# Kernel tuning notes

Measured on AMD Instinct MI355X. Metric: run time of the kernel, lower is better.

The kernel has to match this reference:

```python
"""Two layers of a conditioned hybrid decoder (parallel RG-LRU + chunked GLA branches merged by
learned sigmoid gates, then a SwiGLU FFN), for a prompt group and a sample group that share weights.

Inputs:
  x_prompt (BATCH, SEQ, D_MODEL), x_sample (DEC_BATCH, DEC_SEQ, D_MODEL)
  c_prompt (BATCH, D_MODEL), c_sample (DEC_BATCH, D_MODEL)   per-sequence conditioning vectors
  state_conv (DEPTH, DEC_BATCH, CONV_W-1, D_RNN)   last pre-conv rows of the RG-LRU branch
  state_lru  (DEPTH, DEC_BATCH, D_RNN)             RG-LRU hidden state
  state_gla  (DEPTH, DEC_BATCH, GLA_HEADS, GLA_DK, GLA_DV)  GLA matrix state
  weights stacked with a leading DEPTH axis, plus final_g (D_MODEL,)
Output tuple:
  (y_prompt (BATCH, SEQ, D_MODEL),
   y_sample (DEC_BATCH, DEC_SEQ, D_MODEL),
   new_conv_prompt (DEPTH, BATCH, CONV_W-1, D_RNN),
   new_lru_prompt  (DEPTH, BATCH, D_RNN),
   new_gla_prompt  (DEPTH, BATCH, GLA_HEADS, GLA_DK, GLA_DV),
   new_conv_sample (DEPTH, DEC_BATCH, CONV_W-1, D_RNN),
   new_lru_sample  (DEPTH, DEC_BATCH, D_RNN),
   new_gla_sample  (DEPTH, DEC_BATCH, GLA_HEADS, GLA_DK, GLA_DV))
"""
import jax, jax.numpy as jnp
from jax import lax
import numpy as np

D_MODEL = 1024
BATCH = 8
SEQ = 2048
DEPTH = 2
DEC_BATCH = 128
DEC_SEQ = 4

LRU_BW = 128
D_RNN = (4 * D_MODEL // 3) // LRU_BW * LRU_BW
LRU_BLOCKS = D_RNN // LRU_BW
CONV_W = 4
LRU_C = 8.0
GLA_HEADS = 4
GLA_DK_TOTAL = D_MODEL // 2
GLA_DV_TOTAL = D_MODEL
GLA_DK = GLA_DK_TOTAL // GLA_HEADS
GLA_DV = GLA_DV_TOTAL // GLA_HEADS
GLA_RANK = 16
GLA_TAU = 16.0
GLA_CHUNK = 16
D_FF = ((8 * D_MODEL // 3 + 255) // 256) * 256
EPS = 1e-6
IN_SIZES = (D_RNN, D_RNN, GLA_DK_TOTAL, GLA_DK_TOTAL, GLA_DV_TOTAL, GLA_DV_TOTAL, GLA_RANK, D_MODEL, D_MODEL)
N_IN = sum(IN_SIZES)


def _rmsnorm(x, g):
    xf = x.astype(jnp.float32)
    return xf * lax.rsqrt(jnp.mean(xf * xf, axis=-1, keepdims=True) + EPS) * g.astype(jnp.float32)


def _lin_combine(e1, e2):
    a1, b1 = e1
    a2, b2 = e2
    return a1 * a2, a2 * b1 + b2


def _causal_conv(u, buf, w, b):
    xa = jnp.concatenate([buf.astype(jnp.float32), u], axis=1)
    T = u.shape[1]
    out = b.astype(jnp.float32)
    for i in range(CONV_W):
        out = out + xa[:, i:i + T] * w[i].astype(jnp.float32)
    return out, xa[:, -(CONV_W - 1):]


def _rg_lru(xc, h0, wa, ba, wx, bx, lam):
    B, T, _ = xc.shape
    xb = xc.reshape(B, T, LRU_BLOCKS, LRU_BW)
    r = jax.nn.sigmoid(jnp.einsum('btnw,nwv->btnv', xb, wa.astype(jnp.float32)).reshape(B, T, D_RNN) + ba)
    i = jax.nn.sigmoid(jnp.einsum('btnw,nwv->btnv', xb, wx.astype(jnp.float32)).reshape(B, T, D_RNN) + bx)
    log_a = -LRU_C * jax.nn.softplus(-lam.astype(jnp.float32)) * r
    a = jnp.exp(log_a)
    b = jnp.sqrt(-jnp.expm1(2.0 * log_a)) * (i * xc)
    b = b.at[:, 0].add(a[:, 0] * h0.astype(jnp.float32))
    _, h = lax.associative_scan(_lin_combine, (a, b), axis=1)
    return h, h[:, -1]


def _gla_chunked(q, k, v, g, S0):
    B, T, H, K = q.shape
    V = v.shape[-1]
    C = min(GLA_CHUNK, T)
    n = -(-T // C)
    pad = n * C - T

    def blocks(z):
        z = jnp.pad(z, ((0, 0), (0, pad), (0, 0), (0, 0)))
        return z.reshape(B, n, C, H, z.shape[-1]).transpose(1, 0, 3, 2, 4)

    mask = jnp.tril(jnp.ones((C, C), dtype=bool))[:, :, None]

    def step(S, inp):
        qc, kc, vc, gc = inp
        bc = jnp.cumsum(gc, axis=2)
        decay = jnp.exp(jnp.where(mask, bc[:, :, :, None, :] - bc[:, :, None, :, :], -jnp.inf))
        att = jnp.einsum('bhik,bhjk,bhijk->bhij', qc, kc, decay)
        o = jnp.einsum('bhij,bhjv->bhiv', att, vc) + jnp.einsum('bhik,bhkv->bhiv', qc * jnp.exp(bc), S)
        b_last = bc[:, :, -1:, :]
        S = jnp.exp(b_last[:, :, 0, :])[..., None] * S + jnp.einsum('bhjk,bhjv->bhkv', kc * jnp.exp(b_last - bc), vc)
        return S, o

    S_T, o = lax.scan(step, S0.astype(jnp.float32), (blocks(q), blocks(k), blocks(v), blocks(g)))
    o = o.transpose(1, 0, 3, 2, 4).reshape(B, n * C, H, V)[:, :T]
    return o, S_T


def _layer(x, c, conv_buf, h0, S0, norm1_g, norm2_g, ada_w, ada_b, w_in, conv_w, conv_b,
           lru_wa, lru_ba, lru_wx, lru_bx, lru_lambda, gla_wa2, gla_ba, gla_norm_g,
           proj_a, proj_b, w_out, ffn_w1, ffn_w2):
    B, T, _ = x.shape
    mod = jax.nn.silu(c.astype(jnp.float32)) @ ada_w + ada_b
    sh1, sc1, gt1, sh2, sc2, gt2 = jnp.split(mod[:, None, :], 6, axis=-1)
    h = _rmsnorm(x, norm1_g) * (1.0 + sc1) + sh1
    u = h @ w_in
    idx = [int(s) for s in np.cumsum(IN_SIZES)[:-1]]
    u_x, u_g, u_q, u_k, u_v, u_r, u_lr, u_ga, u_gb = jnp.split(u, idx, axis=-1)
    xc, new_conv = _causal_conv(u_x, conv_buf, conv_w, conv_b)
    h_lru, h_T = _rg_lru(xc, h0, lru_wa, lru_ba, lru_wx, lru_bx, lru_lambda)
    y_a = h_lru * jax.nn.gelu(u_g)
    q = u_q.reshape(B, T, GLA_HEADS, GLA_DK) * (GLA_DK ** -0.5)
    k = u_k.reshape(B, T, GLA_HEADS, GLA_DK)
    v = u_v.reshape(B, T, GLA_HEADS, GLA_DV)
    g = (jax.nn.log_sigmoid(u_lr @ gla_wa2 + gla_ba) / GLA_TAU).reshape(B, T, GLA_HEADS, GLA_DK)
    o, S_T = _gla_chunked(q, k, v, g, S0)
    o = o * lax.rsqrt(jnp.mean(o * o, axis=-1, keepdims=True) + EPS) * gla_norm_g.reshape(GLA_HEADS, GLA_DV)
    y_b = o.reshape(B, T, GLA_DV_TOTAL) * jax.nn.silu(u_r)
    m = jax.nn.sigmoid(u_ga) * (y_a @ proj_a) + jax.nn.sigmoid(u_gb) * (y_b @ proj_b)
    x = (x + gt1 * (m @ w_out)).astype(x.dtype)
    h2 = _rmsnorm(x, norm2_g) * (1.0 + sc2) + sh2
    f1, f2 = jnp.split(h2 @ ffn_w1, 2, axis=-1)
    x = (x + gt2 * ((jax.nn.silu(f1) * f2) @ ffn_w2)).astype(x.dtype)
    return x, new_conv.astype(x.dtype), h_T.astype(x.dtype), S_T.astype(x.dtype)


def setup_inputs(seed: int = 0) -> dict:
    key = jax.random.key(seed)
    ks = jax.random.split(key, 32)
    nrm = jax.random.normal
    D = D_MODEL
    u = jax.random.uniform(ks[20], (DEPTH, D_RNN), minval=0.9, maxval=0.999)
    s = u ** (1.0 / LRU_C)
    lru_lambda = jnp.log(s) - jnp.log1p(-s)
    return {
        "x_prompt": nrm(ks[0], (BATCH, SEQ, D)),
        "x_sample": nrm(ks[1], (DEC_BATCH, DEC_SEQ, D)),
        "c_prompt": nrm(ks[2], (BATCH, D)),
        "c_sample": nrm(ks[3], (DEC_BATCH, D)),
        "state_conv": nrm(ks[4], (DEPTH, DEC_BATCH, CONV_W - 1, D_RNN)) * 0.5,
        "state_lru": nrm(ks[5], (DEPTH, DEC_BATCH, D_RNN)) * 0.5,
        "state_gla": nrm(ks[6], (DEPTH, DEC_BATCH, GLA_HEADS, GLA_DK, GLA_DV)) * 0.3,
        "norm1_g": 1.0 + 0.05 * nrm(ks[7], (DEPTH, D)),
        "norm2_g": 1.0 + 0.05 * nrm(ks[8], (DEPTH, D)),
        "ada_w": nrm(ks[9], (DEPTH, D, 6 * D)) * (0.3 * D ** -0.5),
        "ada_b": 0.05 * nrm(ks[10], (DEPTH, 6 * D)),
        "w_in": nrm(ks[11], (DEPTH, D, N_IN)) * D ** -0.5,
        "conv_w": nrm(ks[12], (DEPTH, CONV_W, D_RNN)) * CONV_W ** -0.5,
        "conv_b": 0.02 * nrm(ks[13], (DEPTH, D_RNN)),
        "lru_wa": nrm(ks[14], (DEPTH, LRU_BLOCKS, LRU_BW, LRU_BW)) * LRU_BW ** -0.5,
        "lru_ba": 0.02 * nrm(ks[15], (DEPTH, D_RNN)),
        "lru_wx": nrm(ks[16], (DEPTH, LRU_BLOCKS, LRU_BW, LRU_BW)) * LRU_BW ** -0.5,
        "lru_bx": 0.02 * nrm(ks[17], (DEPTH, D_RNN)),
        "lru_lambda": lru_lambda,
        "gla_wa2": nrm(ks[18], (DEPTH, GLA_RANK, GLA_DK_TOTAL)) * GLA_RANK ** -0.5,
        "gla_ba": 1.0 + 0.1 * nrm(ks[19], (DEPTH, GLA_DK_TOTAL)),
        "gla_norm_g": 1.0 + 0.05 * nrm(ks[21], (DEPTH, GLA_DV_TOTAL)),
        "proj_a": nrm(ks[22], (DEPTH, D_RNN, D)) * D_RNN ** -0.5,
        "proj_b": nrm(ks[23], (DEPTH, GLA_DV_TOTAL, D)) * GLA_DV_TOTAL ** -0.5,
        "w_out": nrm(ks[24], (DEPTH, D, D)) * D ** -0.5,
        "ffn_w1": nrm(ks[25], (DEPTH, D, 2 * D_FF)) * D ** -0.5,
        "ffn_w2": nrm(ks[26], (DEPTH, D_FF, D)) * D_FF ** -0.5,
        "final_g": 1.0 + 0.05 * nrm(ks[27], (D,)),
    }


def reference(x_prompt, x_sample, c_prompt, c_sample, state_conv, state_lru, state_gla,
              norm1_g, norm2_g, ada_w, ada_b, w_in, conv_w, conv_b, lru_wa, lru_ba, lru_wx, lru_bx,
              lru_lambda, gla_wa2, gla_ba, gla_norm_g, proj_a, proj_b, w_out, ffn_w1, ffn_w2, final_g):
    Bp = x_prompt.shape[0]
    dt = x_prompt.dtype
    xp, xs = x_prompt, x_sample
    conv_p, lru_p, gla_p, conv_s, lru_s, gla_s = [], [], [], [], [], []
    for l in range(DEPTH):
        p = (norm1_g[l], norm2_g[l], ada_w[l], ada_b[l], w_in[l], conv_w[l], conv_b[l],
             lru_wa[l], lru_ba[l], lru_wx[l], lru_bx[l], lru_lambda[l], gla_wa2[l], gla_ba[l],
             gla_norm_g[l], proj_a[l], proj_b[l], w_out[l], ffn_w1[l], ffn_w2[l])
        xp, cb, hT, ST = _layer(xp, c_prompt,
                                jnp.zeros((Bp, CONV_W - 1, D_RNN), dt),
                                jnp.zeros((Bp, D_RNN), dt),
                                jnp.zeros((Bp, GLA_HEADS, GLA_DK, GLA_DV), dt), *p)
        conv_p.append(cb); lru_p.append(hT); gla_p.append(ST)
        xs, cb, hT, ST = _layer(xs, c_sample, state_conv[l], state_lru[l], state_gla[l], *p)
        conv_s.append(cb); lru_s.append(hT); gla_s.append(ST)
    y_prompt = _rmsnorm(xp, final_g).astype(x_prompt.dtype)
    y_sample = _rmsnorm(xs, final_g).astype(x_sample.dtype)
    return (y_prompt, y_sample, jnp.stack(conv_p), jnp.stack(lru_p), jnp.stack(gla_p),
            jnp.stack(conv_s), jnp.stack(lru_s), jnp.stack(gla_s))
```

## Files before the change

kernel.hip:

```cpp
#include <hip/hip_runtime.h>
#include <hip/hip_cooperative_groups.h>
#include <cstdio>
#include <cstdint>
namespace cg = cooperative_groups;

constexpr int D = 1024, MP = 16384, MS = 512, M = MP + MS, NB = 136, SEQ = 2048;
constexpr int DR = 1280, DKT = 512, DVT = 1024, DFF = 2816, NINP = 7936, NMOD = 6144;
constexpr int X0 = 0, G0 = 1280, Q0 = 2560, K0 = 3072, V0 = 3584, R0 = 4608, GA0 = 5632, GB0 = 6656, LR0 = 7680;
constexpr float EPS = 1e-6f;

namespace pg8 {
#define PG8_LAS __attribute__((address_space(3)))
typedef unsigned short bf16_t;
typedef short bf16x8 __attribute__((ext_vector_type(8)));
typedef float f32x4 __attribute__((ext_vector_type(4)));
typedef unsigned u32x4 __attribute__((ext_vector_type(4)));
constexpr int BM = 256, BK = 64, HALF = 128, HTB = HALF * BK * 2  , STAGE_BYTES = 8 * HTB, NXCD = 8, WGM = 8;

__host__ __device__ __forceinline__ int lds_byte(int r, int c) { const int st = (r >> 4) * 2 + (c >> 5), rr = r & 15, cc = c & 31, ob = rr * 64 + cc * 2; return st * 1024 + (ob ^ (((ob >> 9) & 1) << 5)); }
__host__ __device__ __forceinline__ void stage_rc(int b, int& R, int& C) { const int st = b / 1024, sb = b % 1024, swz = sb ^ (((sb >> 9) & 1) << 5); R = (st >> 1) * 16 + swz / 64; C = (st & 1) * 32 + (swz % 64) / 2; }
__host__ __device__ __forceinline__ int perm32(int rho) { const int n = rho >> 4, i = rho & 15; return 8 * (i >> 2) + 4 * n + (i & 3); }

struct Unit { int pm, pn; };
struct Gemm { const bf16_t* A; const bf16_t* Bt; int M, N, K, lda, ldb; };
// ... 282 lines not shown
constexpr size_t WS_EL = WS_P + 32 * MiB;
static_assert(WS_KD + (size_t)1536 * 16384 <= WS_EL && WS_EL + (size_t)1536 * 512 <= WS_END, "KD/EL overlay P");

struct Args {
    const float* in[28]; float* out; unsigned char* ws; int ph_lo, ph_hi;
};
constexpr size_t O_Y = 0, O_CONVP = (size_t)M * D, O_LRUP = O_CONVP + 2 * 8 * 3 * DR, O_GLAP = O_LRUP + 2 * 8 * DR, O_CONVS = O_GLAP + (size_t)2 * 8 * 4 * 128 * 256,
                 O_LRUS = O_CONVS + (size_t)2 * 128 * 3 * DR, O_GLAS = O_LRUS + (size_t)2 * 128 * DR, O_END = O_GLAS + (size_t)2 * 128 * 4 * 128 * 256;

__device__ __forceinline__ float bperm(int srclane, float v) { return __int_as_float(__builtin_amdgcn_ds_bpermute(srclane << 2, __float_as_int(v))); }
__device__ __forceinline__ float wave_sum(float v, int lane) {
#pragma unroll
    for (int o = 1; o < 64; o <<= 1) v += bperm(lane ^ o, v);
    return v;
}
__device__ __forceinline__ int src_col(int np, int mapmode) {
    if (mapmode == 1) { if (np < GA0) return np; if (np < LR0) return np + 16; if (np < LR0 + 16) return np - LR0 + 5632; return -1; }
    if (mapmode == 2) { const int pn = np >> 8, bj = (np >> 7) & 1, j = np & 127; return bj * DFF + pn * 128 + j; }
    return np;
}
__device__ __forceinline__ void transpose_item(const float* W, int K, int N, bf16* WT, int ldt, int koff, int nblk, int mapmode, LAS float* scr, int item, int lane) {
    const int kb = item / nblk, nb = item % nblk, k0 = 64 * kb, n0 = 32 * nb;
    const int sc = src_col(n0 + (lane & 31), mapmode);
#pragma unroll 8
    for (int i = 0; i < 32; ++i) { const int kk = 2 * i + (lane >> 5); scr[kk * 33 + (lane & 31)] = sc >= 0 ? W[(size_t)(k0 + kk) * N + sc] : 0.f; }
    asm volatile("s_waitcnt lgkmcnt(0)" ::: "memory");
    const int c = lane & 7;
#pragma unroll
    for (int j = 0; j < 4; ++j) { const int n = (lane >> 3) + 8 * j; const LAS float* s = scr + (8 * c) * 33 + n;
        u32x4 o; o.x = cvtpk(s[0 * 33], s[1 * 33]); o.y = cvtpk(s[2 * 33], s[3 * 33]); o.z = cvtpk(s[4 * 33], s[5 * 33]); o.w = cvtpk(s[6 * 33], s[7 * 33]);
        *(u32x4*)(WT + (size_t)(n0 + n) * ldt + koff + k0 + 8 * c) = o; }
    asm volatile("s_waitcnt lgkmcnt(0)" ::: "memory");
}
__device__ __forceinline__ void norm_row(const float* xrow, const float* g, const float* sc, const float* sh, bf16* orow, float* orow_f, int lane) {
    const f32x4* xr = (const f32x4*)xrow + lane; f32x4 v[4]; float s = 0.f;
#pragma unroll
    for (int j = 0; j < 4; ++j) { v[j] = xr[64 * j]; s += (v[j].x * v[j].x + v[j].y * v[j].y) + (v[j].z * v[j].z + v[j].w * v[j].w); }
    const float rstd = 1.0f / sqrtf(wave_sum(s, lane) * (1.0f / D) + EPS);
#pragma unroll
    for (int j = 0; j < 4; ++j) { const int col = 4 * lane + 256 * j; const f32x4 gg = *(const f32x4*)(g + col);
        f32x4 o = v[j] * rstd * gg;
        if (orow_f) { *(f32x4*)(orow_f + col) = o; }
        else { const f32x4 a = *(const f32x4*)(sc + col), b = *(const f32x4*)(sh + col); o = o * (a + 1.0f) + b;
            u32x2 w; w.x = cvtpk(o.x, o.y); w.y = cvtpk(o.z, o.w); *(u32x2*)(orow + col) = w; } }
}

struct ScanP { int l; };
typedef const float* fptr_t;
// ... 98 lines not shown
                float Px = bperm(lane - 16, Pi), Qx = bperm(lane - 16, Qi); if (fq == 0) { Px = 1.f; Qx = 0.f; }
                hin = Px * hc + Qx;
            } else { hin = st_lru[(size_t)(bb * 16 + 4 * mt + fq) * DR + ch]; }
            float hv[4];
#pragma unroll
            for (int e = 0; e < 4; ++e) hv[e] = Pe[e] * hin + Qe[e];
            if (!SAMPLE) hc = bperm(48 + fr, hv[3]); else if (!dry) o_lru_s[(size_t)(bb * 16 + 4 * mt + fq) * DR + ch] = hv[3];
#pragma unroll
            for (int e = 0; e < 4; ++e) if (!dry || hv[e] == 1.2345e30f) U[(size_t)(r0 + 16 * mt + 4 * fq + e) * NINP + G0 + ch] = f2bf1(hv[e] * bf2f(gv[mt][e]));
        }
        __syncthreads();
    }
#undef LRU_LOADC
    if (dry) return;
    if (!SAMPLE) {
        if (fq == 0) (OUTP + O_LRUP + (size_t)l * 8 * DR)[(size_t)bb * DR + ch] = hc;
        if (tid < 384) { const int j = tid >> 7, cc = tid & 127; (OUTP + O_CONVP + (size_t)l * 8 * 3 * DR)[((size_t)bb * 3 + j) * DR + n * 128 + cc] = bf2f(U[(size_t)(row0 + SEQ - 3 + j) * NINP + X0 + n * 128 + cc]); }
    } else {
        for (int idx = tid; idx < 6144; idx += NTHR) { const int s = idx / 384, rem = idx % 384, j = rem >> 7, cc = rem & 127;
            (OUTP + O_CONVS + (size_t)l * 128 * 3 * DR)[((size_t)(bb * 16 + s) * 3 + j) * DR + n * 128 + cc] = bf2f(U[(size_t)(row0 + 4 * s + 1 + j) * NINP + X0 + n * 128 + cc]); }
    }
}

__device__ __forceinline__ void gla_prep(LAS unsigned char* lds, int l, int item, int dry = 0) {
    int tid_ = threadIdx.x; asm volatile("" : "+v"(tid_));
    const int tid = tid_;
    LAS float* LRS = (LAS float*)lds; LAS float* TOT = (LAS float*)(lds + 4096);
    const int cidx = item >> 2, h = item & 3;
    const int r0 = cidx < 256 ? (cidx >> 5) * SEQ + (cidx & 31) * 64 : MP + 4 * (cidx - 256), nv = cidx < 256 ? 64 : 4;
    const int c = tid & 127, tg = tid >> 7;
    bf16* const U = (bf16*)(WSP + WS_U);
    float wa2c[16];
#pragma unroll
    for (int r = 0; r < 16; ++r) wa2c[r] = (inp(19) + (size_t)l * 16 * DKT)[r * DKT + h * 128 + c];
    const float gba = (inp(20) + (size_t)l * DKT)[h * 128 + c];
    if (tid < 128) { const int t = tid >> 1, hf = tid & 1; u32x4 a = {0u, 0u, 0u, 0u};
        if (t < nv) a = *(const u32x4*)(U + (size_t)(r0 + t) * NINP + LR0 + 8 * hf);
        const f32x4 l0 = {bflo(a.x), bfhi(a.x), bflo(a.y), bfhi(a.y)}, l1 = {bflo(a.z), bfhi(a.z), bflo(a.w), bfhi(a.w)};
        *(LAS f32x4*)(LRS + t * 16 + 8 * hf) = l0; *(LAS f32x4*)(LRS + t * 16 + 8 * hf + 4) = l1; }
    float qv[16], kv[16];
#pragma unroll
    for (int i = 0; i < 16; ++i) { const int t = 16 * tg + i; qv[i] = 0.f; kv[i] = 0.f;
        if (t < nv) { const bf16* up = U + (size_t)(r0 + t) * NINP + h * 128 + c; qv[i] = bf2f(up[Q0]); kv[i] = bf2f(up[K0]); } }
    __syncthreads();
    float bc[16]; float run = 0.f;
#pragma unroll
// ... 12 lines not shown
    float kdv[16];
#pragma unroll
    for (int i = 0; i < 16; ++i) { const int t = 16 * tg + i; const float bci = bc[i] + off;
        if (t < nv && !dry) { bf16* up = U + (size_t)(r0 + t) * NINP + h * 128 + c; up[Q0] = f2bf1(qv[i] * fexp(bci)); up[K0] = f2bf1(kv[i] * fexp(-bci)); }
        kdv[i] = kv[i] * fexp(blast - bci); }
    { u32x4 k0, k1; k0.x = cvtpk(kdv[0], kdv[1]); k0.y = cvtpk(kdv[2], kdv[3]); k0.z = cvtpk(kdv[4], kdv[5]); k0.w = cvtpk(kdv[6], kdv[7]);
      k1.x = cvtpk(kdv[8], kdv[9]); k1.y = cvtpk(kdv[10], kdv[11]); k1.z = cvtpk(kdv[12], kdv[13]); k1.w = cvtpk(kdv[14], kdv[15]);
      bf16* kd = (bf16*)(WSP + WS_KD) + (size_t)item * 8192 + c * 64 + 16 * tg; if (!dry || k0.x == 0x12345u) { *(u32x4*)kd = k0; *(u32x4*)(kd + 8) = k1; } }
    if (tg == 0 && !dry) ((float*)(WSP + WS_EL))[(size_t)item * 128 + c] = fexp(blast);
    __syncthreads();
}

__device__ __forceinline__ void gla_rec(LAS unsigned char* lds, int l, int h, int vh, int row_base, int nch, int nv_last, int cidx0, const float* S0, float* ST, int dry = 0) {
    int tid_ = threadIdx.x; asm volatile("" : "+v"(tid_));
    const int tid = tid_, lane = tid & 63, w = __builtin_amdgcn_readfirstlane(tid >> 6), fr = lane & 15, fq = lane >> 4;
    LAS bf16* Qs = (LAS bf16*)lds; LAS bf16* Ks = (LAS bf16*)(lds + 17408); LAS bf16* KDT = (LAS bf16*)(lds + 34816); LAS bf16* VT = (LAS bf16*)(lds + 53248);
    LAS bf16* ATT = (LAS bf16*)(lds + 71680); LAS float* EL = (LAS float*)(lds + 80896);
    bf16* const U = (bf16*)(WSP + WS_U); const bf16* const KDg = (const bf16*)(WSP + WS_KD); const float* const ELg = (const float*)(WSP + WS_EL);
    f32x4 S[8];
#pragma unroll
    for (int kt = 0; kt < 8; ++kt)
#pragma unroll
        for (int e = 0; e < 4; ++e) S[kt][e] = S0 ? S0[(size_t)(16 * kt + 4 * fq + e) * 256 + 16 * w + fr] : 0.f;
    u32x4 pq[2], pk[2], pd[2], pv[2]; f32x4 pe = {0.f, 0.f, 0.f, 0.f};
#define GLA_LOADC(ci_) do { const int r0_ = row_base + (ci_) * 64, nv_ = ((ci_) == nch - 1) ? nv_last : 64; const size_t it_ = (size_t)(cidx0 + (ci_)) * 4 + h; \
        _Pragma("unroll") for (int p = 0; p < 2; ++p) { const int idx = tid + 512 * p, t = idx >> 4, seg = idx & 15, tv = idx & 63, sv = idx >> 6; \
            const u32x4 z4 = {0u, 0u, 0u, 0u}; pq[p] = z4; pk[p] = z4; pv[p] = z4; \
            if (t < nv_) { const bf16* up = U + (size_t)(r0_ + t) * NINP + h * 128 + 8 * seg; pq[p] = *(const u32x4*)(up + Q0); pk[p] = *(const u32x4*)(up + K0); } \
            pd[p] = *(const u32x4*)(KDg + it_ * 8192 + idx * 8); \
            if (tv < nv_) pv[p] = *(const u32x4*)(U + (size_t)(r0_ + tv) * NINP + V0 + h * 256 + vh * 128 + 8 * sv); } \
        if (tid < 32) pe = *(const f32x4*)(ELg + it_ * 128 + 4 * tid); } while (0)
    GLA_LOADC(0);
    for (int ci = 0; ci < nch; ++ci) {
        const int r0 = row_base + ci * 64, nv = (ci == nch - 1) ? nv_last : 64;
#pragma unroll
        for (int p = 0; p < 2; ++p) { const int idx = tid + 512 * p, t = idx >> 4, seg = idx & 15, tv = idx & 63, sv = idx >> 6;
            *(LAS u32x4*)(Qs + t * 136 + 8 * seg) = pq[p]; *(LAS u32x4*)(Ks + t * 136 + 8 * seg) = pk[p];
            *(LAS u32x4*)(KDT + (idx >> 3) * 72 + (idx & 7) * 8) = pd[p];
            LAS bf16* vp = VT + (8 * sv) * 72 + tv; const u32x4 vv = pv[p];
            vp[0] = (bf16)(vv.x & 0xffffu); vp[72] = (bf16)(vv.x >> 16); vp[144] = (bf16)(vv.y & 0xffffu); vp[216] = (bf16)(vv.y >> 16);
            vp[288] = (bf16)(vv.z & 0xffffu); vp[360] = (bf16)(vv.z >> 16); vp[432] = (bf16)(vv.w & 0xffffu); vp[504] = (bf16)(vv.w >> 16); }
        if (tid < 32) *(LAS f32x4*)(EL + 4 * tid) = pe;
        __syncthreads();
        if (ci + 1 < nch) GLA_LOADC(ci + 1);
        { const int it = w >> 1;
#pragma unroll
          for (int jj = 0; jj < 2; ++jj) { const int jt = (w & 1) * 2 + jj; f32x4 a4 = {0.f, 0.f, 0.f, 0.f};
#pragma unroll
            for (int ks = 0; ks < 4; ++ks) { const bf16x8 a = *(const LAS bf16x8*)(Ks + (16 * jt + fr) * 136 + 32 * ks + 8 * fq), b = *(const LAS bf16x8*)(Qs + (16 * it + fr) * 136 + 32 * ks + 8 * fq);
                a4 = MFMA16(a, b, a4); }
            const int i = 16 * it + fr;
#pragma unroll
            for (int e = 0; e < 4; ++e) if (16 * jt + 4 * fq + e > i) a4[e] = 0.f;
            u32x2 o2; o2.x = cvtpk(a4[0], a4[1]); o2.y = cvtpk(a4[2], a4[3]);
            *(LAS u32x2*)(ATT + i * 72 + 16 * jt + 4 * fq) = o2; } }
        __syncthreads();
        bf16x8 vb[2], Sp[4];
#pragma unroll
        for (int js = 0; js < 2; ++js) vb[js] = *(const LAS bf16x8*)(VT + (16 * w + fr) * 72 + 32 * js + 8 * fq);
#pragma unroll
        for (int ks = 0; ks < 4; ++ks) { u32x4 pk4; const f32x4 s0 = S[2 * ks], s1 = S[2 * ks + 1];
            pk4.x = cvtpk(s0[0], s0[1]); pk4.y = cvtpk(s0[2], s0[3]); pk4.z = cvtpk(s1[0], s1[1]); pk4.w = cvtpk(s1[2], s1[3]); Sp[ks] = __builtin_bit_cast(bf16x8, pk4); }
        f32x4 o[4];
#pragma unroll
        for (int it = 0; it < 4; ++it) { f32x4 oo = {0.f, 0.f, 0.f, 0.f};
#pragma unroll
            for (int js = 0; js < 2; ++js) if (2 * js <= it) { const bf16x8 aa = *(const LAS bf16x8*)(ATT + (16 * it + fr) * 72 + 32 * js + 8 * fq); oo = MFMA16(aa, vb[js], oo); }
#pragma unroll
            for (int ks = 0; ks < 4; ++ks) { const u32x2 lo = *(const LAS u32x2*)(Qs + (16 * it + fr) * 136 + 32 * ks + 4 * fq), hi = *(const LAS u32x2*)(Qs + (16 * it + fr) * 136 + 32 * ks + 16 + 4 * fq);
                u32x4 q4; q4.x = lo.x; q4.y = lo.y; q4.z = hi.x; q4.w = hi.y; oo = MFMA16(__builtin_bit_cast(bf16x8, q4), Sp[ks], oo); }
            o[it] = oo; }
#pragma unroll
        for (int kt = 0; kt < 8; ++kt) { const f32x4 el = *(const LAS f32x4*)(EL + 16 * kt + 4 * fq); S[kt] *= el; }
#pragma unroll
        for (int js = 0; js < 2; ++js)
#pragma unroll
            for (int kt = 0; kt < 8; ++kt) { const bf16x8 a = *(const LAS bf16x8*)(KDT + (16 * kt + fr) * 72 + 32 * js + 8 * fq); S[kt] = MFMA16(a, vb[js], S[kt]); }
#pragma unroll
        for (int it = 0; it < 4; ++it)
#pragma unroll
            for (int e = 0; e < 4; ++e) { const int row = 16 * it + 4 * fq + e;
                if (row < nv && (!dry || o[it][e] == 1.2345e30f)) U[(size_t)(r0 + row) * NINP + V0 + h * 256 + vh * 128 + 16 * w + fr] = f2bf1(o[it][e]); }
        __syncthreads();
    }
#undef GLA_LOADC
#pragma unroll
    for (int kt = 0; kt < 8; ++kt)
#pragma unroll
        for (int e = 0; e < 4; ++e) if (!dry || S[kt][e] == 1.2345e30f) ST[(size_t)(16 * kt + 4 * fq + e) * 256 + 16 * w + fr] = S[kt][e];
}
__device__ __forceinline__ void gla_fin_row(bf16* U, const float* gnorm, int row, int lane, int dry = 0) {
    const u32x4* op = (const u32x4*)(U + (size_t)row * NINP + V0 + 16 * lane); u32x4* rp = (u32x4*)(U + (size_t)row * NINP + R0 + 16 * lane);
    const u32x4 o0 = op[0], o1 = op[1], r0 = rp[0], r1 = rp[1];
    float ov[16] = {bflo(o0.x), bfhi(o0.x), bflo(o0.y), bfhi(o0.y), bflo(o0.z), bfhi(o0.z), bflo(o0.w), bfhi(o0.w), bflo(o1.x), bfhi(o1.x), bflo(o1.y), bfhi(o1.y), bflo(o1.z), bfhi(o1.z), bflo(o1.w), bfhi(o1.w)};
    const float rv[16] = {bflo(r0.x), bfhi(r0.x), bflo(r0.y), bfhi(r0.y), bflo(r0.z), bfhi(r0.z), bflo(r0.w), bfhi(r0.w), bflo(r1.x), bfhi(r1.x), bflo(r1.y), bfhi(r1.y), bflo(r1.z), bfhi(r1.z), bflo(r1.w), bfhi(r1.w)};
    float ss = 0.f;
#pragma unroll
    for (int i = 0; i < 16; ++i) ss += ov[i] * ov[i];
    ss += bperm(lane ^ 1, ss); ss += bperm(lane ^ 2, ss); ss += bperm(lane ^ 4, ss); ss += bperm(lane ^ 8, ss);
    const float rstd = 1.0f / sqrtf(ss * (1.0f / 256.0f) + EPS);
    const f32x4* gp = (const f32x4*)(gnorm + 16 * lane);
#pragma unroll
    for (int j = 0; j < 4; ++j) { const f32x4 g = gp[j];
#pragma unroll
        for (int e = 0; e < 4; ++e) ov[4 * j + e] = ov[4 * j + e] * rstd * g[e] * rv[4 * j + e]; }
    u32x4 w0, w1; w0.x = cvtpk(ov[0], ov[1]); w0.y = cvtpk(ov[2], ov[3]); w0.z = cvtpk(ov[4], ov[5]); w0.w = cvtpk(ov[6], ov[7]);
// ... 130 lines not shown
#endif
#ifndef PROBE_REC
#define PROBE_REC 0
#endif
#ifndef PROBE_FIN
#define PROBE_FIN 0
#endif
#ifndef REP
#define REP 1
#endif
#ifndef SCM
#define SCM 15
#endif
#ifndef DBG_MASK
#define DBG_MASK 0x7ffff
#endif
#define PHON(k) ((DBG_MASK >> ((k) < 10 ? (k) : (k) - 8)) & 1)
#define IN(k) (lo <= (k) && (k) < hi)
#define SEAM(k) do { if (lo <= (k) && (k) + 1 < hi) { if ((k) == 0) grid.sync(); else xcd_barrier(xbar); } } while (0)

    for (int rp0_ = 0; rp0_ < 1 + (PROBE_P0 ? (hi > 22) : 0); ++rp0_) if (IN(0)) {
        PHASE_LOCALS
        LAS float* scr = (LAS float*)(lds + wave * 16384);
        constexpr int I_WIN = 16 * 248, I_PA = 20 * 32, I_PB = 16 * 32, I_WO = 16 * 32, I_W1 = 16 * 176, I_W2 = 44 * 32, I_ADA = 16 * 192;
        constexpr int I_L = I_WIN + I_PA + I_PB + I_WO + I_W1 + I_W2 + I_ADA;
        for (int it = gw; it < 2 * I_L; it += NGW) {
            const int l = it / I_L; int r = it % I_L;
            if (r < I_WIN) { transpose_item(inp(11) + (size_t)l * D * 7696, D, 7696, (bf16*)(ws + WS_WIN + l * SZ_WIN), D, 0, 248, 1, scr, r, lane); continue; } r -= I_WIN;
            if (r < I_PA) { transpose_item(inp(22) + (size_t)l * DR * D, DR, D, (bf16*)(ws + WS_WPJ + l * SZ_WPJ), DR + DVT, 0, 32, 0, scr, r, lane); continue; } r -= I_PA;
            if (r < I_PB) { transpose_item(inp(23) + (size_t)l * DVT * D, DVT, D, (bf16*)(ws + WS_WPJ + l * SZ_WPJ), DR + DVT, DR, 32, 0, scr, r, lane); continue; } r -= I_PB;
            if (r < I_WO) { transpose_item(inp(24) + (size_t)l * D * D, D, D, (bf16*)(ws + WS_WOUT + l * SZ_WOUT), D, 0, 32, 0, scr, r, lane); continue; } r -= I_WO;
            if (r < I_W1) { transpose_item(inp(25) + (size_t)l * D * 2 * DFF, D, 2 * DFF, (bf16*)(ws + WS_W1 + l * SZ_W1), D, 0, 176, 2, scr, r, lane); continue; } r -= I_W1;
            if (r < I_W2) { transpose_item(inp(26) + (size_t)l * DFF * D, DFF, D, (bf16*)(ws + WS_W2 + l * SZ_W2), DFF, 0, 32, 0, scr, r, lane); continue; } r -= I_W2;
            transpose_item(inp(9) + (size_t)l * D * NMOD, D, NMOD, (bf16*)(ws + WS_ADA + l * SZ_ADA), D, 0, 192, 0, scr, r, lane);
        }
        bf16* WG = (bf16*)(ws + WS_WG);
        for (int idx = bx * NTHR + tid; idx < 2 * 10 * 256 * 128; idx += G * NTHR) {
            const int l = idx / 327680, r = idx % 327680, n = r >> 15, vv = (r >> 7) & 255, wi = r & 127;
            const float* src = (vv < 128 ? inp(14) : inp(16)) + ((size_t)(l * 10 + n) * 128 + wi) * 128 + (vv & 127);
            WG[idx] = f2bf1(*src);
        }
        for (int idx = bx * NTHR + tid; idx < 256 * D; idx += G * NTHR) {
            const int row = idx >> 10, col = idx & 1023; float v = 0.f;
            if (row < 8) v = inp(2)[row * D + col]; else if (row < NB) v = inp(3)[(row - 8) * D + col];
            CS[idx] = f2bf1(v * fsigmoid(v));
        }
    }
    SEAM(0);
    for (int rp1_ = 0; rp1_ < 1 + (PROBE_P0 ? (hi > 22) : 0); ++rp1_) if (IN(1)) {
        for (int l = 0; l < 2; ++l) {
            pg8::Gemm g{CS, (const bf16*)(ws + WS_ADA + l * SZ_ADA), 256, NMOD, D, D, D}; pg8::StaticOrder S; S.init(256, NMOD, G, (bx + 128 * l) % G);
            pg8::EpiMod E{MOD + (size_t)l * NB * NMOD, inp(10) + (size_t)l * NMOD};
            pg8::gemm_phase<pg8::EpiMod, pg8::StaticOrder, true, true>(lds, g, S, E);
        }
    }
    SEAM(1);
    for (int l = 0; l < 2; ++l) {
        const int pb = 2 + 10 * l;
#define modl (MOD + (size_t)l * NB * NMOD)
        if (IN(pb)) {
            PHASE_LOCALS
            for (int row = gw; row < M; row += NGW) {
                const float* xr = l == 0 ? (row < MP ? inp(0) + (size_t)row * D : inp(1) + (size_t)(row - MP) * D) : X + (size_t)row * D;
                const float* mb = modl + (size_t)row_batch(row) * NMOD;
                norm_row(xr, inp(7) + l * D, mb + 1024, mb, HN + (size_t)row * D, nullptr, lane);
            }
        }
        SEAM(pb);
        if (IN(pb + 1)) {
            pg8::Gemm g{HN, (const bf16*)(ws + WS_WIN + l * SZ_WIN), M, NINP, D, D, D}; pg8::StaticOrder S; S.init(M, NINP, G, bx);
            pg8::EpiWin E{U};
            pg8::gemm_phase<pg8::EpiWin, pg8::StaticOrder, true, true>(lds, g, S, E);
        }
        SEAM(pb + 1);
        if (IN(pb + 2)) {
            const int nrep = 1 + (PROBE_PREP ? (hi > 22) : 0);
            for (int rp_ = 0; rp_ < nrep; ++rp_) { const int dry = rp_ < nrep - 1;
            for (int item = bx; item < 1536; item += G) gla_prep(lds, l, item, dry); }
        }
        SEAM(pb + 2);
        if (IN(pb + 3)) {
            ScanP P; P.l = l;
            float* const o_gla_p = OUTP + O_GLAP + (size_t)l * 8 * 4 * 32768; float* const o_gla_s = OUTP + O_GLAS + (size_t)l * 128 * 4 * 32768;
            const int nrep = 1 + (PROBE_REC ? (hi > 22) : 0);
            for (int rp_ = 0; rp_ < nrep; ++rp_) { const int dry = rp_ < nrep - 1; const int dryg = dry | (PROBE_REC == 2 && nrep == 2), dryl = dry | (PROBE_REC == 3 && nrep == 2), drys = dry | (PROBE_REC == 4 && nrep == 2); (void)dryg; (void)dryl; (void)drys;
            if (bx < 64) { if (PROBE_REC <= 1 || PROBE_REC == 2 || !dry) { const int b = bx >> 3, h = (bx >> 1) & 3, vh = bx & 1; gla_rec(lds, l, h, vh, b * SEQ, SEQ / 64, 64, b * 32, nullptr, o_gla_p + (size_t)(b * 4 + h) * 32768 + vh * 128, dry); } }
            else if (bx < 144) { if (PROBE_REC <= 1 || PROBE_REC == 3 || !dry) lru_item<false>(lds, P, bx - 64, dry); }
            else if (PROBE_REC <= 1 || PROBE_REC == 4 || !dry) {
                for (int j = bx - 144; j < 1104; j += (G - 144)) {
                    if (j < 1024) { const int b = j >> 3, h = (j >> 1) & 3, vh = j & 1;
                        gla_rec(lds, l, h, vh, MP + b * 4, 1, 4, 256 + b, inp(6) + (size_t)l * 128 * 4 * 32768 + (size_t)(b * 4 + h) * 32768 + vh * 128, o_gla_s + (size_t)(b * 4 + h) * 32768 + vh * 128, dry); }
                    else lru_item<true>(lds, P, j - 1024, dry);
                }
            }
            if (nrep > 1) __syncthreads(); }
        }
        SEAM(pb + 3);
        if (IN(pb + 4)) {
            PHASE_LOCALS
            const int nrep = 1 + (PROBE_FIN ? (hi > 22) : 0);
            for (int rp_ = 0; rp_ < nrep; ++rp_) { const int dry = rp_ < nrep - 1;
            for (int row = gw; row < M; row += NGW) gla_fin_row(U, inp(21) + (size_t)l * DVT, row, lane, dry); }
        }
        SEAM(pb + 4);
        if (IN(pb + 5)) {
            const bf16* wpj = (const bf16*)(ws + WS_WPJ + l * SZ_WPJ);
            { pg8::Gemm g{U + G0, wpj, MP, D, DR, NINP, DR + DVT}; pg8::StaticOrder S; S.init(MP, D, G, bx); pg8::EpiProj E{U, PB, HN, 0};
              pg8::gemm_phase<pg8::EpiProj, pg8::StaticOrder, true, true>(lds, g, S, E); }
            { pg8::Gemm g{U + R0, wpj + DR, MP, D, DVT, NINP, DR + DVT}; pg8::StaticOrder S; S.init(MP, D, G, bx); pg8::EpiProj E{U, PB, HN, 1};
              pg8::gemm_phase<pg8::EpiProj, pg8::StaticOrder, true, true>(lds, g, S, E); }
            if (bx >= G - 128) {
                const int j = G - 1 - bx, rt = j >> 4, ct = j & 15; const int rowt = MP + 64 * rt, colt = 64 * ct;
                f32x4 aa[2] = {{0.f, 0.f, 0.f, 0.f}, {0.f, 0.f, 0.f, 0.f}}, ab[2] = {{0.f, 0.f, 0.f, 0.f}, {0.f, 0.f, 0.f, 0.f}};
                small_gemm(lds, U + (size_t)rowt * NINP + G0, NINP, wpj + (size_t)colt * (DR + DVT), DR + DVT, DR, aa);
                small_gemm(lds, U + (size_t)rowt * NINP + R0, NINP, wpj + (size_t)colt * (DR + DVT) + DR, DR + DVT, DVT, ab);
                int t_ = threadIdx.x; asm volatile("" : "+v"(t_)); const int lane = t_ & 63, w = t_ >> 6, fr = lane & 15, fq = lane >> 4;
#pragma unroll
                for (int n = 0; n < 2; ++n)
// ... 106 lines not shown
```

Before: 2.367 ms.

## Rebalance scan phase with split LRU items, dynamic queue, and overlapped weight transposes

The prompt RG-LRU scan now runs as half-channel items across 160 blocks instead of 80. The sample GLA/LRU items are handed out through an atomic work queue, so blocks take the next item as they finish. The weight transposes (except the ada weights) move into the modulation GEMM phase on the blocks that GEMM does not use. The GLA recurrence double-buffers chunk prefetch two chunks ahead, and the transpose gathers all global loads into registers before writing to LDS. Together these aim to cut scan-phase load imbalance and exposed latency, at the cost of more registers and an atomic counter that must be reset between calls.

```diff
diff --git a/kernel.hip b/kernel.hip
--- a/kernel.hip
+++ b/kernel.hip
@@ -328,8 +328,11 @@
 __device__ __forceinline__ void transpose_item(const float* W, int K, int N, bf16* WT, int ldt, int koff, int nblk, int mapmode, LAS float* scr, int item, int lane) {
     const int kb = item / nblk, nb = item % nblk, k0 = 64 * kb, n0 = 32 * nb;
     const int sc = src_col(n0 + (lane & 31), mapmode);
-#pragma unroll 8
-    for (int i = 0; i < 32; ++i) { const int kk = 2 * i + (lane >> 5); scr[kk * 33 + (lane & 31)] = sc >= 0 ? W[(size_t)(k0 + kk) * N + sc] : 0.f; }
+    float v[32];
+#pragma unroll
+    for (int i = 0; i < 32; ++i) { const int kk = 2 * i + (lane >> 5); v[i] = sc >= 0 ? W[(size_t)(k0 + kk) * N + sc] : 0.f; }
+#pragma unroll
+    for (int i = 0; i < 32; ++i) { const int kk = 2 * i + (lane >> 5); scr[kk * 33 + (lane & 31)] = v[i]; }
     asm volatile("s_waitcnt lgkmcnt(0)" ::: "memory");
     const int c = lane & 7;
 #pragma unroll
@@ -474,6 +477,97 @@
     }
 }
 
+__device__ __forceinline__ void lru_half_item(LAS unsigned char* lds, int l, int item) {
+    int tid_ = threadIdx.x; asm volatile("" : "+v"(tid_));
+    const int tid = tid_, lane = tid & 63, w = __builtin_amdgcn_readfirstlane(tid >> 6), fr = lane & 15, fq = lane >> 4, ct = w & 3, rh = w >> 2;
+    const int hf = item & 1, n = (item >> 1) % 10, bb = (item >> 1) / 10;
+    const int row0 = bb * SEQ; constexpr int nch = SEQ / 64;
+    LAS bf16* XC = (LAS bf16*)lds; LAS float* HX = (LAS float*)(lds + 17408); LAS float* HC = (LAS float*)(lds + 17664);
+    bf16* const U = (bf16*)(WSP + WS_U);
+    const bf16* wg = (const bf16*)(WSP + WS_WG + l * SZ_WG) + (size_t)n * 256 * 128;
+    bf16x8 Bw[2][4];
+#pragma unroll
+    for (int nt = 0; nt < 2; ++nt)
+#pragma unroll
+        for (int ks = 0; ks < 4; ++ks) Bw[nt][ks] = *(const bf16x8*)(wg + (size_t)(nt * 128 + hf * 64 + 16 * ct + fr) * 128 + 32 * ks + 8 * fq);
+    const int chl = hf * 64 + 16 * ct + fr, ch = n * 128 + chl;
+    const float ba = (inp(15) + (size_t)l * DR)[ch], bx = (inp(17) + (size_t)l * DR)[ch], lam = (inp(18) + (size_t)l * DR)[ch];
+    const float cl = -8.0f * log1pf(expf(-lam));
+    const int cg = tid & 15, tt = tid >> 4, cch = n * 128 + 8 * cg;
+    float cw[4][8], cb[8];
+#pragma unroll
+    for (int i = 0; i < 4; ++i)
+#pragma unroll
+        for (int j = 0; j < 8; ++j) cw[i][j] = (inp(12) + (size_t)l * 4 * DR)[i * DR + cch + j];
+#pragma unroll
+    for (int j = 0; j < 8; ++j) cb[j] = (inp(13) + (size_t)l * DR)[cch + j];
+    if (tid < 64) HC[tid] = 0.f;
+    float hlast = 0.f;
+    u32x4 uq[2][4];
+#define LRU_LOADC(c_) do { _Pragma("unroll") for (int p = 0; p < 2; ++p) _Pragma("unroll") for (int d = 0; d < 4; ++d) { const int tl_ = tt + 32 * p; const u32x4 z4 = {0u, 0u, 0u, 0u}; uq[p][d] = z4; \
+        if ((c_) * 64 + tl_ - d >= 0) uq[p][d] = *(const u32x4*)(U + (size_t)(row0 + (c_) * 64 + tl_ - d) * NINP + X0 + cch); } } while (0)
+    LRU_LOADC(0);
+    for (int c = 0; c < nch; ++c) {
+        const int r0 = row0 + c * 64;
+#pragma unroll
+        for (int p = 0; p < 2; ++p) {
+            const int tl = tt + 32 * p; float xc[8];
+#pragma unroll
+            for (int j = 0; j < 8; ++j) xc[j] = cb[j];
+#pragma unroll
+            for (int d = 0; d < 4; ++d) { const u32x4 q = uq[p][d];
+                const float uv[8] = {bflo(q.x), bfhi(q.x), bflo(q.y), bfhi(q.y), bflo(q.z), bfhi(q.z), bflo(q.w), bfhi(q.w)};
+#pragma unroll
+                for (int j = 0; j < 8; ++j) xc[j] += cw[3 - d][j] * uv[j]; }
+            u32x4 o; o.x = cvtpk(xc[0], xc[1]); o.y = cvtpk(xc[2], xc[3]); o.z = cvtpk(xc[4], xc[5]); o.w = cvtpk(xc[6], xc[7]);
+            *(LAS u32x4*)(XC + tl * 136 + 8 * cg) = o;
+        }
+        __syncthreads();
+        if (c + 1 < nch) LRU_LOADC(c + 1);
+        bf16 gv[2][4];
+#pragma unroll
+        for (int mi = 0; mi < 2; ++mi)
+#pragma unroll
+            for (int e = 0; e < 4; ++e) gv[mi][e] = U[(size_t)(r0 + 32 * rh + 16 * mi + 4 * fq + e) * NINP + G0 + ch];
+        f32x4 acc[2][2];
+#pragma unroll
+        for (int mi = 0; mi < 2; ++mi) { acc[mi][0] = (f32x4){0.f, 0.f, 0.f, 0.f}; acc[mi][1] = (f32x4){0.f, 0.f, 0.f, 0.f};
+#pragma unroll
+            for (int ks = 0; ks < 4; ++ks) { const bf16x8 a = *(const LAS bf16x8*)(XC + (32 * rh + 16 * mi + fr) * 136 + 32 * ks + 8 * fq);
+                acc[mi][0] = MFMA16(a, Bw[0][ks], acc[mi][0]); acc[mi][1] = MFMA16(a, Bw[1][ks], acc[mi][1]); } }
+        float Pe[2][4], Qe[2][4], Px[2], Qx[2], PT[2], QT[2];
+#pragma unroll
+        for (int mi = 0; mi < 2; ++mi) {
+#pragma unroll
+            for (int e = 0; e < 4; ++e) { const int tl = 32 * rh + 16 * mi + 4 * fq + e;
+                const float r = fsigmoid(acc[mi][0][e] + ba), ii = fsigmoid(acc[mi][1][e] + bx), la = cl * r, a = fexp(la), x2 = 2.0f * la;
+                const float om = (x2 > -0.1f) ? -x2 * (1.0f + x2 * (0.5f + x2 * (0.16666667f + x2 * 0.041666668f))) : 1.0f - a * a;
+                const float xcv = bf2f(XC[tl * 136 + chl]), bv = __builtin_amdgcn_sqrtf(om) * ii * xcv;
+                if (e == 0) { Pe[mi][0] = a; Qe[mi][0] = bv; } else { Pe[mi][e] = a * Pe[mi][e - 1]; Qe[mi][e] = a * Qe[mi][e - 1] + bv; } }
+            float Pi = Pe[mi][3], Qi = Qe[mi][3];
+            { const float Pp = bperm(lane - 16, Pi), Qp = bperm(lane - 16, Qi); if (fq >= 1) { Qi = Pi * Qp + Qi; Pi = Pi * Pp; } }
+            { const float Pp = bperm(lane - 32, Pi), Qp = bperm(lane - 32, Qi); if (fq >= 2) { Qi = Pi * Qp + Qi; Pi = Pi * Pp; } }
+            float px = bperm(lane - 16, Pi), qx = bperm(lane - 16, Qi); if (fq == 0) { px = 1.f; qx = 0.f; }
+            Px[mi] = px; Qx[mi] = qx;
+            PT[mi] = bperm(48 + fr, Pi); QT[mi] = bperm(48 + fr, Qi);
+        }
+        const float P32 = PT[1] * PT[0], Q32 = PT[1] * QT[0] + QT[1];
+        float hs = 0.f;
+        if (rh == 0) { hs = HC[16 * ct + fr]; if (fq == 0) HX[16 * ct + fr] = P32 * hs + Q32; }
+        __syncthreads();
+        if (rh == 1) { hs = HX[16 * ct + fr]; hlast = P32 * hs + Q32; if (fq == 0) HC[16 * ct + fr] = hlast; }
+        const float hs1 = PT[0] * hs + QT[0];
+#pragma unroll
+        for (int mi = 0; mi < 2; ++mi) { const float hin = Px[mi] * (mi == 0 ? hs : hs1) + Qx[mi];
+#pragma unroll
+            for (int e = 0; e < 4; ++e) U[(size_t)(r0 + 32 * rh + 16 * mi + 4 * fq + e) * NINP + G0 + ch] = f2bf1((Pe[mi][e] * hin + Qe[mi][e]) * bf2f(gv[mi][e])); }
+    }
+#undef LRU_LOADC
+    if (rh == 1 && fq == 0) (OUTP + O_LRUP + (size_t)l * 8 * DR)[(size_t)bb * DR + ch] = hlast;
+    if (tid < 192) { const int j = tid >> 6, cc = hf * 64 + (tid & 63); (OUTP + O_CONVP + (size_t)l * 8 * 3 * DR)[((size_t)bb * 3 + j) * DR + n * 128 + cc] = bf2f(U[(size_t)(row0 + SEQ - 3 + j) * NINP + X0 + n * 128 + cc]); }
+    __syncthreads();
+}
+
 __device__ __forceinline__ void gla_prep(LAS unsigned char* lds, int l, int item, int dry = 0) {
     int tid_ = threadIdx.x; asm volatile("" : "+v"(tid_));
     const int tid = tid_;
@@ -532,27 +626,30 @@
     for (int kt = 0; kt < 8; ++kt)
 #pragma unroll
         for (int e = 0; e < 4; ++e) S[kt][e] = S0 ? S0[(size_t)(16 * kt + 4 * fq + e) * 256 + 16 * w + fr] : 0.f;
-    u32x4 pq[2], pk[2], pd[2], pv[2]; f32x4 pe = {0.f, 0.f, 0.f, 0.f};
-#define GLA_LOADC(ci_) do { const int r0_ = row_base + (ci_) * 64, nv_ = ((ci_) == nch - 1) ? nv_last : 64; const size_t it_ = (size_t)(cidx0 + (ci_)) * 4 + h; \
+    u32x4 pq[2][2], pk[2][2], pd[2][2], pv[2][2]; f32x4 pe[2] = {{0.f, 0.f, 0.f, 0.f}, {0.f, 0.f, 0.f, 0.f}};
+#define GLA_LOADC(ci_, u_) do { const int r0_ = row_base + (ci_) * 64, nv_ = ((ci_) == nch - 1) ? nv_last : 64; const size_t it_ = (size_t)(cidx0 + (ci_)) * 4 + h; \
         _Pragma("unroll") for (int p = 0; p < 2; ++p) { const int idx = tid + 512 * p, t = idx >> 4, seg = idx & 15, tv = idx & 63, sv = idx >> 6; \
-            const u32x4 z4 = {0u, 0u, 0u, 0u}; pq[p] = z4; pk[p] = z4; pv[p] = z4; \
-            if (t < nv_) { const bf16* up = U + (size_t)(r0_ + t) * NINP + h * 128 + 8 * seg; pq[p] = *(const u32x4*)(up + Q0); pk[p] = *(const u32x4*)(up + K0); } \
-            pd[p] = *(const u32x4*)(KDg + it_ * 8192 + idx * 8); \
-            if (tv < nv_) pv[p] = *(const u32x4*)(U + (size_t)(r0_ + tv) * NINP + V0 + h * 256 + vh * 128 + 8 * sv); } \
-        if (tid < 32) pe = *(const f32x4*)(ELg + it_ * 128 + 4 * tid); } while (0)
-    GLA_LOADC(0);
-    for (int ci = 0; ci < nch; ++ci) {
+            const u32x4 z4 = {0u, 0u, 0u, 0u}; pq[u_][p] = z4; pk[u_][p] = z4; pv[u_][p] = z4; \
+            if (t < nv_) { const bf16* up = U + (size_t)(r0_ + t) * NINP + h * 128 + 8 * seg; pq[u_][p] = *(const u32x4*)(up + Q0); pk[u_][p] = *(const u32x4*)(up + K0); } \
+            pd[u_][p] = *(const u32x4*)(KDg + it_ * 8192 + idx * 8); \
+            if (tv < nv_) pv[u_][p] = *(const u32x4*)(U + (size_t)(r0_ + tv) * NINP + V0 + h * 256 + vh * 128 + 8 * sv); } \
+        if (tid < 32) pe[u_] = *(const f32x4*)(ELg + it_ * 128 + 4 * tid); } while (0)
+    GLA_LOADC(0, 0);
+    if (nch > 1) GLA_LOADC(1, 1);
+    for (int c2 = 0; c2 < nch; c2 += 2) {
+#pragma unroll
+      for (int u = 0; u < 2; ++u) { const int ci = c2 + u; if (ci < nch) {
         const int r0 = row_base + ci * 64, nv = (ci == nch - 1) ? nv_last : 64;
 #pragma unroll
         for (int p = 0; p < 2; ++p) { const int idx = tid + 512 * p, t = idx >> 4, seg = idx & 15, tv = idx & 63, sv = idx >> 6;
-            *(LAS u32x4*)(Qs + t * 136 + 8 * seg) = pq[p]; *(LAS u32x4*)(Ks + t * 136 + 8 * seg) = pk[p];
-            *(LAS u32x4*)(KDT + (idx >> 3) * 72 + (idx & 7) * 8) = pd[p];
-            LAS bf16* vp = VT + (8 * sv) * 72 + tv; const u32x4 vv = pv[p];
+            *(LAS u32x4*)(Qs + t * 136 + 8 * seg) = pq[u][p]; *(LAS u32x4*)(Ks + t * 136 + 8 * seg) = pk[u][p];
+            *(LAS u32x4*)(KDT + (idx >> 3) * 72 + (idx & 7) * 8) = pd[u][p];
+            LAS bf16* vp = VT + (8 * sv) * 72 + tv; const u32x4 vv = pv[u][p];
             vp[0] = (bf16)(vv.x & 0xffffu); vp[72] = (bf16)(vv.x >> 16); vp[144] = (bf16)(vv.y & 0xffffu); vp[216] = (bf16)(vv.y >> 16);
             vp[288] = (bf16)(vv.z & 0xffffu); vp[360] = (bf16)(vv.z >> 16); vp[432] = (bf16)(vv.w & 0xffffu); vp[504] = (bf16)(vv.w >> 16); }
-        if (tid < 32) *(LAS f32x4*)(EL + 4 * tid) = pe;
+        if (tid < 32) *(LAS f32x4*)(EL + 4 * tid) = pe[u];
         __syncthreads();
-        if (ci + 1 < nch) GLA_LOADC(ci + 1);
+        if (ci + 2 < nch) GLA_LOADC(ci + 2, u);
         { const int it = w >> 1;
 #pragma unroll
           for (int jj = 0; jj < 2; ++jj) { const int jt = (w & 1) * 2 + jj; f32x4 a4 = {0.f, 0.f, 0.f, 0.f};
@@ -592,6 +689,7 @@
             for (int e = 0; e < 4; ++e) { const int row = 16 * it + 4 * fq + e;
                 if (row < nv && (!dry || o[it][e] == 1.2345e30f)) U[(size_t)(r0 + row) * NINP + V0 + h * 256 + vh * 128 + 16 * w + fr] = f2bf1(o[it][e]); }
         __syncthreads();
+      } }
     }
 #undef GLA_LOADC
 #pragma unroll
@@ -768,18 +866,9 @@
     for (int rp0_ = 0; rp0_ < 1 + (PROBE_P0 ? (hi > 22) : 0); ++rp0_) if (IN(0)) {
         PHASE_LOCALS
         LAS float* scr = (LAS float*)(lds + wave * 16384);
-        constexpr int I_WIN = 16 * 248, I_PA = 20 * 32, I_PB = 16 * 32, I_WO = 16 * 32, I_W1 = 16 * 176, I_W2 = 44 * 32, I_ADA = 16 * 192;
-        constexpr int I_L = I_WIN + I_PA + I_PB + I_WO + I_W1 + I_W2 + I_ADA;
-        for (int it = gw; it < 2 * I_L; it += NGW) {
-            const int l = it / I_L; int r = it % I_L;
-            if (r < I_WIN) { transpose_item(inp(11) + (size_t)l * D * 7696, D, 7696, (bf16*)(ws + WS_WIN + l * SZ_WIN), D, 0, 248, 1, scr, r, lane); continue; } r -= I_WIN;
-            if (r < I_PA) { transpose_item(inp(22) + (size_t)l * DR * D, DR, D, (bf16*)(ws + WS_WPJ + l * SZ_WPJ), DR + DVT, 0, 32, 0, scr, r, lane); continue; } r -= I_PA;
-            if (r < I_PB) { transpose_item(inp(23) + (size_t)l * DVT * D, DVT, D, (bf16*)(ws + WS_WPJ + l * SZ_WPJ), DR + DVT, DR, 32, 0, scr, r, lane); continue; } r -= I_PB;
-            if (r < I_WO) { transpose_item(inp(24) + (size_t)l * D * D, D, D, (bf16*)(ws + WS_WOUT + l * SZ_WOUT), D, 0, 32, 0, scr, r, lane); continue; } r -= I_WO;
-            if (r < I_W1) { transpose_item(inp(25) + (size_t)l * D * 2 * DFF, D, 2 * DFF, (bf16*)(ws + WS_W1 + l * SZ_W1), D, 0, 176, 2, scr, r, lane); continue; } r -= I_W1;
-            if (r < I_W2) { transpose_item(inp(26) + (size_t)l * DFF * D, DFF, D, (bf16*)(ws + WS_W2 + l * SZ_W2), DFF, 0, 32, 0, scr, r, lane); continue; } r -= I_W2;
-            transpose_item(inp(9) + (size_t)l * D * NMOD, D, NMOD, (bf16*)(ws + WS_ADA + l * SZ_ADA), D, 0, 192, 0, scr, r, lane);
-        }
+        constexpr int I_ADA = 16 * 192;
+        for (int it = gw; it < 2 * I_ADA; it += NGW) { const int l = it / I_ADA, r = it % I_ADA;
+            transpose_item(inp(9) + (size_t)l * D * NMOD, D, NMOD, (bf16*)(ws + WS_ADA + l * SZ_ADA), D, 0, 192, 0, scr, r, lane); }
         bf16* WG = (bf16*)(ws + WS_WG);
         for (int idx = bx * NTHR + tid; idx < 2 * 10 * 256 * 128; idx += G * NTHR) {
             const int l = idx / 327680, r = idx % 327680, n = r >> 15, vv = (r >> 7) & 255, wi = r & 127;
@@ -794,10 +883,25 @@
     }
     SEAM(0);
     for (int rp1_ = 0; rp1_ < 1 + (PROBE_P0 ? (hi > 22) : 0); ++rp1_) if (IN(1)) {
-        for (int l = 0; l < 2; ++l) {
-            pg8::Gemm g{CS, (const bf16*)(ws + WS_ADA + l * SZ_ADA), 256, NMOD, D, D, D}; pg8::StaticOrder S; S.init(256, NMOD, G, (bx + 128 * l) % G);
+        if (bx < 48) { const int l = bx / 24;
+            pg8::Gemm g{CS, (const bf16*)(ws + WS_ADA + l * SZ_ADA), 256, NMOD, D, D, D}; pg8::StaticOrder S; S.init(256, NMOD, G, bx % 24);
             pg8::EpiMod E{MOD + (size_t)l * NB * NMOD, inp(10) + (size_t)l * NMOD};
             pg8::gemm_phase<pg8::EpiMod, pg8::StaticOrder, true, true>(lds, g, S, E);
+        } else {
+            PHASE_LOCALS
+            LAS float* scr = (LAS float*)(lds + wave * 16384);
+            const int gw2 = (bx - 48) * NWAVES + wave, NGW2 = (G - 48) * NWAVES;
+            constexpr int I_WIN = 16 * 248, I_PA = 20 * 32, I_PB = 16 * 32, I_WO = 16 * 32, I_W1 = 16 * 176, I_W2 = 44 * 32;
+            constexpr int I_L = I_WIN + I_PA + I_PB + I_WO + I_W1 + I_W2;
+            for (int it = gw2; it < 2 * I_L; it += NGW2) {
+                const int l = it / I_L; int r = it % I_L;
+                if (r < I_WIN) { transpose_item(inp(11) + (size_t)l * D * 7696, D, 7696, (bf16*)(ws + WS_WIN + l * SZ_WIN), D, 0, 248, 1, scr, r, lane); continue; } r -= I_WIN;
+                if (r < I_PA) { transpose_item(inp(22) + (size_t)l * DR * D, DR, D, (bf16*)(ws + WS_WPJ + l * SZ_WPJ), DR + DVT, 0, 32, 0, scr, r, lane); continue; } r -= I_PA;
+                if (r < I_PB) { transpose_item(inp(23) + (size_t)l * DVT * D, DVT, D, (bf16*)(ws + WS_WPJ + l * SZ_WPJ), DR + DVT, DR, 32, 0, scr, r, lane); continue; } r -= I_PB;
+                if (r < I_WO) { transpose_item(inp(24) + (size_t)l * D * D, D, D, (bf16*)(ws + WS_WOUT + l * SZ_WOUT), D, 0, 32, 0, scr, r, lane); continue; } r -= I_WO;
+                if (r < I_W1) { transpose_item(inp(25) + (size_t)l * D * 2 * DFF, D, 2 * DFF, (bf16*)(ws + WS_W1 + l * SZ_W1), D, 0, 176, 2, scr, r, lane); continue; } r -= I_W1;
+                transpose_item(inp(26) + (size_t)l * DFF * D, DFF, D, (bf16*)(ws + WS_W2 + l * SZ_W2), DFF, 0, 32, 0, scr, r, lane);
+            }
         }
     }
     SEAM(1);
@@ -828,18 +932,19 @@
         if (IN(pb + 3)) {
             ScanP P; P.l = l;
             float* const o_gla_p = OUTP + O_GLAP + (size_t)l * 8 * 4 * 32768; float* const o_gla_s = OUTP + O_GLAS + (size_t)l * 128 * 4 * 32768;
-            const int nrep = 1 + (PROBE_REC ? (hi > 22) : 0);
-            for (int rp_ = 0; rp_ < nrep; ++rp_) { const int dry = rp_ < nrep - 1; const int dryg = dry | (PROBE_REC == 2 && nrep == 2), dryl = dry | (PROBE_REC == 3 && nrep == 2), drys = dry | (PROBE_REC == 4 && nrep == 2); (void)dryg; (void)dryl; (void)drys;
-            if (bx < 64) { if (PROBE_REC <= 1 || PROBE_REC == 2 || !dry) { const int b = bx >> 3, h = (bx >> 1) & 3, vh = bx & 1; gla_rec(lds, l, h, vh, b * SEQ, SEQ / 64, 64, b * 32, nullptr, o_gla_p + (size_t)(b * 4 + h) * 32768 + vh * 128, dry); } }
-            else if (bx < 144) { if (PROBE_REC <= 1 || PROBE_REC == 3 || !dry) lru_item<false>(lds, P, bx - 64, dry); }
-            else if (PROBE_REC <= 1 || PROBE_REC == 4 || !dry) {
-                for (int j = bx - 144; j < 1104; j += (G - 144)) {
-                    if (j < 1024) { const int b = j >> 3, h = (j >> 1) & 3, vh = j & 1;
-                        gla_rec(lds, l, h, vh, MP + b * 4, 1, 4, 256 + b, inp(6) + (size_t)l * 128 * 4 * 32768 + (size_t)(b * 4 + h) * 32768 + vh * 128, o_gla_s + (size_t)(b * 4 + h) * 32768 + vh * 128, dry); }
-                    else lru_item<true>(lds, P, j - 1024, dry);
-                }
-            }
-            if (nrep > 1) __syncthreads(); }
+            if (bx < 64) { const int nrep = 1 + (PROBE_REC == 2 ? (hi > 22) : 0); for (int rp_ = 0; rp_ < nrep; ++rp_) { const int b = bx >> 3, h = (bx >> 1) & 3, vh = bx & 1; gla_rec(lds, l, h, vh, b * SEQ, SEQ / 64, 64, b * 32, nullptr, o_gla_p + (size_t)(b * 4 + h) * 32768 + vh * 128, rp_ < nrep - 1); } }
+            else if (bx < 224) { lru_half_item(lds, l, bx - 64); }
+            { unsigned* qc = (unsigned*)(WSP + WS_BAR) + 8192 + 64 * l; volatile LAS unsigned* qs = (volatile LAS unsigned*)(lds + 131072 + 128);
+              for (;;) {
+                __syncthreads();
+                if (threadIdx.x == 0) *qs = atomicAdd(qc, 1u);
+                __syncthreads();
+                const int j = (int)*qs;
+                if (j >= 1104) break;
+                if (j < 80) lru_item<true>(lds, P, j);
+                else { const int jj = j - 80, b = jj >> 3, h = (jj >> 1) & 3, vh = jj & 1;
+                    gla_rec(lds, l, h, vh, MP + b * 4, 1, 4, 256 + b, inp(6) + (size_t)l * 128 * 4 * 32768 + (size_t)(b * 4 + h) * 32768 + vh * 128, o_gla_s + (size_t)(b * 4 + h) * 32768 + vh * 128); }
+              } }
         }
         SEAM(pb + 3);
         if (IN(pb + 4)) {
```

Measured after the change: 2.303 ms. 1.03x faster.
